# Performance work log

Hardware: AMD Instinct MI355X
Metric: run time of the kernel (lower is better)

Reference implementation:

```python
import math
import jax, jax.numpy as jnp
from jax import lax

D_MODEL = 1024
BATCH = 16
SEQ = 2048
DEPTH = 2

CTX_LEN = 256
GRID_W = 64
Q_BLOCK = 128
ROPE_THETA = 10000.0
EPS = 1e-6
HEAD_DIM = 64
N_BRANCH = 4
BRANCH_WIDTH = 4 * HEAD_DIM
MLA_HEADS = 4
MLA_Q_LORA = 192
MLA_KV_LORA = 128
MLA_NOPE = 64
MLA_ROPE = 32
MLA_V = 64
MLA_QK = MLA_NOPE + MLA_ROPE
NA_HEADS = 4
NA_ROWS = 8
NA_COLS = 16
DIFF_HEADS = 4
DIFF_DIM = 32
GQA_HEADS = 4
GQA_KV_HEADS = 2
D_FF = 4 * D_MODEL
SPLIT_SIZES = (MLA_Q_LORA, MLA_KV_LORA, MLA_ROPE,
               3 * NA_HEADS * HEAD_DIM,
               3 * DIFF_HEADS * 2 * DIFF_DIM,
               (GQA_HEADS + 2 * GQA_KV_HEADS) * HEAD_DIM,
               N_BRANCH * D_MODEL)
IN_COLS = sum(SPLIT_SIZES)


def rmsnorm(x, g):
    xf = x.astype(jnp.float32)
    y = xf * lax.rsqrt(jnp.mean(xf * xf, axis=-1, keepdims=True) + EPS)
    return (y * g.astype(jnp.float32)).astype(x.dtype)


def modulate(h, shift, scale):
    return h * (1.0 + scale) + shift


def split_last(z, sizes):
    parts, start = [], 0
    for n in sizes:
        parts.append(z[..., start:start + n])
        start += n
    return parts


def flat_heads(o):
    return o.reshape(*o.shape[:2], -1)


def rope_tables(rows, cols, rot_dim):
    n = rot_dim // 4
    inv_freq = jnp.power(ROPE_THETA, -jnp.arange(n, dtype=jnp.float32) / n)
    ang_r = rows.astype(jnp.float32)[:, None] * inv_freq
    ang_c = cols.astype(jnp.float32)[:, None] * inv_freq
    ang = jnp.concatenate([ang_r, ang_r, ang_c, ang_c], axis=-1)
    return jnp.cos(ang), jnp.sin(ang)


def apply_rope(t, cos, sin):
    shape = (cos.shape[0],) + (1,) * (t.ndim - 3) + (cos.shape[-1],)
    cos, sin = cos.reshape(shape), sin.reshape(shape)
    t1, t2, t3, t4 = jnp.split(t, 4, axis=-1)
    rot = jnp.concatenate([-t2, t1, -t4, t3], axis=-1)
    return (t * cos + rot * sin).astype(t.dtype)


def sweep_query_blocks(fn, q):
    B, S = q.shape[:2]
    nb = S // Q_BLOCK
    qb = jnp.moveaxis(q.reshape(B, nb, Q_BLOCK, *q.shape[2:]), 1, 0)
    out = lax.map(fn, qb)
    return jnp.moveaxis(out, 0, 1).reshape(B, S, *out.shape[3:])


def gqa_attention(q, k, v):
    B, _, H, d = q.shape
    n_kv = k.shape[2]
    G = H // n_kv
    scale = d ** -0.5

    def block(qb):
        qb = qb.reshape(B, Q_BLOCK, n_kv, G, d)
        s = jnp.einsum('bqngd,bknd->bngqk', qb, k).astype(jnp.float32) * scale
        p = jax.nn.softmax(s, axis=-1).astype(v.dtype)
        o = jnp.einsum('bngqk,bknd->bqngd', p, v)
        return o.reshape(B, Q_BLOCK, H, v.shape[-1])

    return sweep_query_blocks(block, q)


def mla_mixer(zl, zc, rope, g_qa, w_uq, g_kva, w_ukv, g_q, g_k, need_ctx):
    cos, sin = rope

    def queries(cq):
        q = (rmsnorm(cq, g_qa) @ w_uq).reshape(*cq.shape[:2], MLA_HEADS, MLA_QK)
        return rmsnorm(q, g_q)

    def keys_values(ckv, k_rope):
        kv = (rmsnorm(ckv, g_kva) @ w_ukv).reshape(*ckv.shape[:2], MLA_HEADS, MLA_NOPE + MLA_V)
        k_rope = jnp.broadcast_to(k_rope[:, :, None, :], (*k_rope.shape[:2], MLA_HEADS, MLA_ROPE))
        k = jnp.concatenate([kv[..., :MLA_NOPE], k_rope], axis=-1)
        return rmsnorm(k, g_k), kv[..., MLA_NOPE:]

    def rotate(t):
        return jnp.concatenate([t[..., :MLA_NOPE], apply_rope(t[..., MLA_NOPE:], cos, sin)], axis=-1)

    cq, ckv, kr = zl
    cq_c, ckv_c, kr_c = zc
    ql = rotate(queries(cq))
    kl, vl = keys_values(ckv, kr)
    kl = rotate(kl)
    k_ctx, v_ctx = keys_values(ckv_c, kr_c)
    o = gqa_attention(ql, jnp.concatenate([kl, k_ctx], axis=1), jnp.concatenate([vl, v_ctx], axis=1))
    o_c = flat_heads(gqa_attention(queries(cq_c), k_ctx, v_ctx)) if need_ctx else None
    return flat_heads(o), o_c


def na_mixer(zl, zc, g_q, g_k, rpb, need_ctx):
    def qkv(z):
        z = z.reshape(*z.shape[:2], 3, NA_HEADS, HEAD_DIM)
        return rmsnorm(z[:, :, 0], g_q), rmsnorm(z[:, :, 1], g_k), z[:, :, 2]

    ql, kl, vl = qkv(zl)
    qc, k_ctx, v_ctx = qkv(zc)
    B, S = ql.shape[:2]
    n_rows = S // GRID_W
    win_r = min(NA_ROWS, n_rows)
    win_c = NA_COLS
    n_nb = win_r * win_c
    scale = HEAD_DIM ** -0.5

    def to_grid(t):
        return t.reshape(B, n_rows, GRID_W, NA_HEADS, HEAD_DIM)

    k_grid, v_grid = to_grid(kl), to_grid(vl)
    row_start = jnp.clip(jnp.arange(n_rows) - win_r // 2, 0, n_rows - win_r)
    col = jnp.arange(GRID_W)
    col_idx = jnp.clip(col - win_c // 2, 0, GRID_W - win_c)[:, None] + jnp.arange(win_c)
    dc = col_idx - col[:, None] + (NA_COLS - 1)

    def row_block(args):
        q_row, r = args
        r0 = row_start[r]
        k_nb = jnp.take(lax.dynamic_slice_in_dim(k_grid, r0, win_r, axis=1), col_idx, axis=2)
        v_nb = jnp.take(lax.dynamic_slice_in_dim(v_grid, r0, win_r, axis=1), col_idx, axis=2)
        dr = r0 + jnp.arange(win_r) - r + (NA_ROWS - 1)
        bias = rpb[:, dr[:, None, None], dc[None, :, :]].transpose(0, 2, 1, 3)
        s_nb = jnp.einsum('bqhd,brqchd->bhqrc', q_row, k_nb).astype(jnp.float32) * scale + bias.astype(jnp.float32)
        s_ctx = jnp.einsum('bqhd,bkhd->bhqk', q_row, k_ctx).astype(jnp.float32) * scale
        p = jax.nn.softmax(jnp.concatenate([s_nb.reshape(B, NA_HEADS, GRID_W, n_nb), s_ctx], axis=-1), axis=-1)
        p = p.astype(v_nb.dtype)
        p_nb = p[..., :n_nb].reshape(B, NA_HEADS, GRID_W, win_r, win_c)
        return (jnp.einsum('bhqrc,brqchd->bqhd', p_nb, v_nb)
                + jnp.einsum('bhqk,bkhd->bqhd', p[..., n_nb:], v_ctx))

    out = lax.map(row_block, (jnp.moveaxis(to_grid(ql), 1, 0), jnp.arange(n_rows)))
    o = jnp.moveaxis(out, 0, 1).reshape(B, S, NA_HEADS * HEAD_DIM)
    o_c = flat_heads(gqa_attention(qc, k_ctx, v_ctx)) if need_ctx else None
    return o, o_c


def diff_mixer(zl, zc, rope, g_q, g_k, lq1, lk1, lq2, lk2, g_sub, lam_init, need_ctx):
    cos, sin = rope
    width = DIFF_HEADS * 2 * DIFF_DIM

    def qk(z, which, g):
        t = z[..., which * width:(which + 1) * width].reshape(*z.shape[:2], DIFF_HEADS, 2, DIFF_DIM)
        return rmsnorm(t, g)

    def vals(z):
        return z[..., 2 * width:].reshape(*z.shape[:2], DIFF_HEADS, 2 * DIFF_DIM)

    lam = (jnp.exp(jnp.sum(lq1.astype(jnp.float32) * lk1.astype(jnp.float32)))
           - jnp.exp(jnp.sum(lq2.astype(jnp.float32) * lk2.astype(jnp.float32))) + lam_init)
    scale = DIFF_DIM ** -0.5

    def attend(q, k, v):
        def block(qb):
            s = jnp.einsum('bqhmd,bkhmd->bhmqk', qb, k).astype(jnp.float32) * scale
            p = jax.nn.softmax(s, axis=-1)
            p_diff = (p[:, :, 0] - lam * p[:, :, 1]).astype(v.dtype)
            return jnp.einsum('bhqk,bkhd->bqhd', p_diff, v)
        o = rmsnorm(sweep_query_blocks(block, q), g_sub) * (1.0 - lam_init)
        return flat_heads(o)

    ql = apply_rope(qk(zl, 0, g_q), cos, sin)
    kl = apply_rope(qk(zl, 1, g_k), cos, sin)
    vl = vals(zl)
    k_ctx, v_ctx = qk(zc, 1, g_k), vals(zc)
    o = attend(ql, jnp.concatenate([kl, k_ctx], axis=1), jnp.concatenate([vl, v_ctx], axis=1))
    o_c = attend(qk(zc, 0, g_q), k_ctx, v_ctx) if need_ctx else None
    return o, o_c


def gqa_mixer(zl, zc, rope, g_q, g_k, need_ctx):
    cos, sin = rope
    nq, nkv = GQA_HEADS * HEAD_DIM, GQA_KV_HEADS * HEAD_DIM

    def qkv(z):
        q = rmsnorm(z[..., :nq].reshape(*z.shape[:2], GQA_HEADS, HEAD_DIM), g_q)
        k = rmsnorm(z[..., nq:nq + nkv].reshape(*z.shape[:2], GQA_KV_HEADS, HEAD_DIM), g_k)
        v = z[..., nq + nkv:].reshape(*z.shape[:2], GQA_KV_HEADS, HEAD_DIM)
        return q, k, v

    ql, kl, vl = qkv(zl)
    qc, k_ctx, v_ctx = qkv(zc)
    ql, kl = apply_rope(ql, cos, sin), apply_rope(kl, cos, sin)
    o = gqa_attention(ql, jnp.concatenate([kl, k_ctx], axis=1), jnp.concatenate([vl, v_ctx], axis=1))
    o_c = flat_heads(gqa_attention(qc, k_ctx, v_ctx)) if need_ctx else None
    return flat_heads(o), o_c


def merge_branches(branches, z_gate, w_branch, w_out):
    o = jnp.stack(branches, axis=2)
    proj = jnp.einsum('bsnw,nwd->bsnd', o, w_branch)
    gate = jax.nn.sigmoid(z_gate.reshape(*z_gate.shape[:2], N_BRANCH, D_MODEL))
    return jnp.sum(gate * proj, axis=2) @ w_out


def sq_relu_mlp(h, w_up, w_down):
    return jnp.square(jax.nn.relu(h @ w_up)) @ w_down


def setup_inputs(seed: int = 0) -> dict:
    key = jax.random.key(seed)
    k = jax.random.split(key, 31)
    L, D = DEPTH, D_MODEL

    def nrm(i, shape, scale):
        return scale * jax.random.normal(k[i], shape, jnp.float32)

    def gain(i, shape):
        return 1.0 + nrm(i, shape, 0.1)

    return {
        'x': nrm(0, (BATCH, SEQ, D), 1.0),
        'c': nrm(1, (BATCH, D), 1.0),
        'ctx': nrm(2, (BATCH, CTX_LEN, D), 1.0),
        'c_ctx': nrm(3, (D,), 1.0),
        'w_ada': nrm(4, (L, D, 6 * D), 0.5 * D ** -0.5),
        'b_ada': nrm(5, (L, 6 * D), 0.02),
        'g_norm1': gain(6, (L, D)),
        'g_norm2': gain(7, (L, D)),
        'w_in': nrm(8, (L, D, IN_COLS), D ** -0.5),
        'g_mla_qa': gain(9, (L, MLA_Q_LORA)),
        'w_mla_uq': nrm(10, (L, MLA_Q_LORA, MLA_HEADS * MLA_QK), MLA_Q_LORA ** -0.5),
        'g_mla_kva': gain(11, (L, MLA_KV_LORA)),
        'w_mla_ukv': nrm(12, (L, MLA_KV_LORA, MLA_HEADS * (MLA_NOPE + MLA_V)), MLA_KV_LORA ** -0.5),
        'g_mla_q': gain(13, (L, MLA_QK)),
        'g_mla_k': gain(14, (L, MLA_QK)),
        'g_na_q': gain(15, (L, HEAD_DIM)),
        'g_na_k': gain(16, (L, HEAD_DIM)),
        'na_rpb': nrm(17, (L, NA_HEADS, 2 * NA_ROWS - 1, 2 * NA_COLS - 1), 0.02),
        'g_diff_q': gain(18, (L, DIFF_DIM)),
        'g_diff_k': gain(19, (L, DIFF_DIM)),
        'diff_lq1': nrm(20, (L, DIFF_DIM), 0.1),
        'diff_lk1': nrm(21, (L, DIFF_DIM), 0.1),
        'diff_lq2': nrm(22, (L, DIFF_DIM), 0.1),
        'diff_lk2': nrm(23, (L, DIFF_DIM), 0.1),
        'g_diff_sub': gain(24, (L, 2 * DIFF_DIM)),
        'g_gqa_q': gain(25, (L, HEAD_DIM)),
        'g_gqa_k': gain(26, (L, HEAD_DIM)),
        'w_branch': nrm(27, (L, N_BRANCH, BRANCH_WIDTH, D), BRANCH_WIDTH ** -0.5),
        'w_out': nrm(28, (L, D, D), D ** -0.5),
        'w_up': nrm(29, (L, D, D_FF), D ** -0.5),
# ... rest of the reference not shown
```

## Files before the change

### kernel.hip

```cpp
#include <hip/hip_runtime.h>
#include <hip/hip_cooperative_groups.h>
#include <cstdio>
namespace cg = cooperative_groups;

typedef _Float16 half_t;
typedef __attribute__((ext_vector_type(8))) _Float16 h8;
typedef __attribute__((ext_vector_type(4))) _Float16 h4;
typedef __attribute__((ext_vector_type(4))) float f4;
typedef __attribute__((ext_vector_type(16))) float f16v;

#define DI __device__ __forceinline__
#define LAS __attribute__((address_space(3)))

constexpr int NB = 16, SEQ = 2048, CTX = 256, TOK = 2304, NTOK = NB * TOK;
constexpr float LOG2E = 1.4426950408889634f;
constexpr float EPS = 1e-6f;

constexpr int NQK = 2048;
constexpr int NVT = 768;
constexpr int ZS = 576;
constexpr size_t W_QK = 0;
constexpr size_t W_V = W_QK + (size_t)NQK * 1024;
constexpr size_t W_GATE = W_V + (size_t)NVT * 1024;
constexpr size_t W_BR = W_GATE + (size_t)4096 * 1024;
constexpr size_t W_OUT = W_BR + (size_t)4 * 1024 * 256;
constexpr size_t W_UP = W_OUT + (size_t)1024 * 1024;
constexpr size_t W_DOWN = W_UP + (size_t)4096 * 1024;
constexpr size_t W_UQ = W_DOWN + (size_t)1024 * 4096;
constexpr size_t W_UK = W_UQ + (size_t)512 * 256;
constexpr size_t W_UV = W_UK + (size_t)256 * 256;
constexpr size_t W_LAYER = W_UV + (size_t)256 * 256;

constexpr size_t al256(size_t x) { return (x + 255) & ~(size_t)255; }
constexpr size_t OFF_BAR = 0;
constexpr size_t OFF_W = 16384;
constexpr size_t OFF_MOD = al256(OFF_W + 2 * W_LAYER * 2);
constexpr size_t OFF_XC = al256(OFF_MOD + (size_t)2 * 17 * 6144 * 4);
constexpr size_t OFF_H = al256(OFF_XC + (size_t)NB * CTX * 1024 * 4);
constexpr size_t OFF_BIG = al256(OFF_H + (size_t)NTOK * 1024 * 2);
constexpr size_t B_O = 0;
constexpr size_t B_QM = B_O + (size_t)NTOK * 1024;
constexpr size_t B_KM = B_QM + (size_t)NTOK * 384;
constexpr size_t B_VTM = B_KM + (size_t)NTOK * 384;
constexpr size_t B_QNA = B_VTM + (size_t)NTOK * 256;
constexpr size_t B_KNA = B_QNA + (size_t)NTOK * 256;
constexpr size_t B_VTNA = B_KNA + (size_t)NTOK * 256;
constexpr size_t B_QDF = B_VTNA + (size_t)NTOK * 256;
constexpr size_t B_KDF = B_QDF + (size_t)NTOK * 256;
constexpr size_t B_VTDF = B_KDF + (size_t)NTOK * 256;
constexpr size_t B_QG = B_VTDF + (size_t)NTOK * 256;
constexpr size_t B_KG = B_QG + (size_t)NTOK * 256;
constexpr size_t B_VTG = B_KG + (size_t)NTOK * 128;
constexpr size_t B_ZMLA = B_VTG + (size_t)NTOK * 128;
constexpr size_t B_END = B_ZMLA + (size_t)NTOK * ZS;
constexpr size_t B_M = B_O + (size_t)NTOK * 1024;
constexpr size_t GSLAB = (size_t)64 * 256 * 4096;
constexpr size_t B_G0 = B_M + (size_t)NTOK * 1024;
constexpr size_t B_P5END = B_G0 + GSLAB;
constexpr size_t B_U = 0;
constexpr size_t B_MAX = B_END > B_P5END ? B_END : B_P5END;
constexpr size_t WS_NEED = OFF_BIG + B_MAX * 2;
static_assert(B_MAX >= (size_t)NTOK * 4096, "u must fit");
static_assert(WS_NEED <= (size_t)536870912, "workspace budget");

constexpr int NTHR = 512, NWAVE = 8;
constexpr int GEMM_LDS = 131072;
constexpr int SMEM_BYTES = GEMM_LDS + 16;

struct Params {
  const float *x, *c, *ctx, *c_ctx, *w_ada, *b_ada, *g_norm1, *g_norm2, *w_in;
  const float *g_mla_qa, *w_mla_uq, *g_mla_kva, *w_mla_ukv, *g_mla_q, *g_mla_k;
  const float *g_na_q, *g_na_k, *na_rpb;
  const float *g_diff_q, *g_diff_k, *lq1, *lk1, *lq2, *lk2, *g_diff_sub;
  const float *g_gqa_q, *g_gqa_k, *w_branch, *w_out, *w_up, *w_down;
  float* out;
  char* ws;
};


typedef const Params __attribute__((address_space(4))) * KPtr;
DI KPtr kp() {
  KPtr q = (KPtr)__builtin_amdgcn_kernarg_segment_ptr();
  asm volatile("" : "+s"(q));
  return q;
}

DI int tid_opaque(int wv_) {
  unsigned z = 0u;
  asm volatile("" : "+v"(z));
  int t = (wv_ << 6) | (int)__builtin_amdgcn_mbcnt_hi(~0u, __builtin_amdgcn_mbcnt_lo(~0u, z));
  asm volatile("" : "+v"(t));
  return t;
}

DI float wave_sum(float v) {
#pragma unroll
  for (int o = 32; o > 0; o >>= 1) v += __shfl_xor(v, o);
  return v;
}

#define XB_TMO      128
#define XB_XCNT(j)  (256  + 64 * (j))
#define XB_XSUB(j)  (1280 + 64 * (j))
#define XB_XGEN(j)  (2304 + 64 * (j))
#define XB_TOP      3328
#define XB_TOPGEN   3392
#define XCD_BAR_WORDS 3456
#define XB_SPIN_CAP (1u << 22)
DI unsigned xb_ld(unsigned* p) { return __hip_atomic_load(p, __ATOMIC_RELAXED, __HIP_MEMORY_SCOPE_AGENT); }
DI unsigned xb_add(unsigned* p, unsigned v) { return __hip_atomic_fetch_add(p, v, __ATOMIC_RELAXED, __HIP_MEMORY_SCOPE_AGENT); }
DI unsigned xb_xcc_id() { return (unsigned)__builtin_amdgcn_s_getreg((3 << 11) | 20) & 0xFu; }
#define XB_SPIN(cond, bar) do { unsigned _sp = 0; while (cond) { __builtin_amdgcn_s_sleep(1); \
    if ((++_sp & 255u) == 0u) { if (xb_ld(&(bar)[XB_TMO])) break; if (_sp > XB_SPIN_CAP) { atomicAdd(&(bar)[XB_TMO], 1u); break; } } } } while (0)
DI void xcd_barrier_post(unsigned* bar, int wv_) {
// ... 61 lines not shown
    const int kq = tid >> 6, nn = tid & 63;
    float acc[17];
#pragma unroll
    for (int b = 0; b < 17; ++b) acc[b] = 0.f;
    const float* wp = p->w_ada + (size_t)l * 1024 * 6144 + (size_t)(kq * 128) * 6144 + n0 + nn;
    const float* sp = sil + kq * 128;
#pragma unroll 4
    for (int k = 0; k < 128; ++k) {
      const float wv = wp[(size_t)k * 6144];
#pragma unroll
      for (int b = 0; b < 17; ++b) acc[b] += sp[b * 1024 + k] * wv;
    }
    __syncthreads();
    float* red = (float*)smem;
#pragma unroll
    for (int b = 0; b < 17; ++b) red[(kq * 17 + b) * 64 + nn] = acc[b];
    __syncthreads();
    for (int idx = tid; idx < 17 * 64; idx += NTHR) {
      float s = p->b_ada[l * 6144 + n0 + (idx & 63)];
#pragma unroll
      for (int q = 0; q < 8; ++q) s += red[q * 17 * 64 + idx];
      mods[((size_t)l * 17 + (idx >> 6)) * 6144 + n0 + (idx & 63)] = s;
    }
  }
  __syncthreads();
}

DI void tconv_job(const float* src, int ld, int c0, int K, int Kvalid, int Nvalid, int Npad, half_t* dst, int& base,
                  float* tile, int wv_) {
  const int nnt = Npad / 64, tot = (K / 64) * nnt;
  const int G = gridDim.x;
  const int start = (int)((blockIdx.x + G - (base % G)) % G);
  const int tid_ = tid_opaque(wv_);
  const int tx = tid_ & 63, ty = tid_ >> 6;
  for (int t = start; t < tot; t += G) {
    const int kt = t / nnt, nt = t % nnt;
    __syncthreads();
#pragma unroll 4
    for (int i = 0; i < 8; ++i) {
      const int k = i * 8 + ty, n = nt * 64 + tx;
      tile[k * 65 + tx] = (n < Nvalid && kt * 64 + k < Kvalid) ? src[(size_t)(kt * 64 + k) * ld + c0 + n] : 0.f;
    }
    __syncthreads();
#pragma unroll 4
    for (int i = 0; i < 8; ++i) {
      const int n = i * 8 + ty;
      dst[(size_t)(nt * 64 + n) * K + kt * 64 + tx] = (half_t)tile[tx * 65 + n];
    }
  }
  base += tot;
}

DI void phase_norm(const float* xl, const float* xc, const float* gam, const float* mods_l, int sh_off,
                   int sc_off, half_t* h, bool skip_ctx, int wv_) {
  const int tid_ = tid_opaque(wv_);
  const int wave = tid_ >> 6, lane = tid_ & 63;
  for (int g = blockIdx.x * NWAVE + wave; g < NTOK; g += gridDim.x * NWAVE) {
    const int b = g / TOK, t = g - b * TOK;
    const bool isctx = t >= SEQ;
    if (isctx && skip_ctx) continue;
    const float* src = isctx ? xc + ((size_t)b * CTX + (t - SEQ)) * 1024 : xl + ((size_t)b * SEQ + t) * 1024;
    const float* mod = mods_l + (size_t)(isctx ? 16 : b) * 6144;
    float4 v[4];
    float ss = 0.f;
#pragma unroll
    for (int i = 0; i < 4; ++i) {
      v[i] = *(const float4*)(src + i * 256 + lane * 4);
      ss += v[i].x * v[i].x + v[i].y * v[i].y + v[i].z * v[i].z + v[i].w * v[i].w;
    }
    ss = wave_sum(ss);
    const float rstd = rsqrtf(ss * (1.f / 1024.f) + EPS);
#pragma unroll
    for (int i = 0; i < 4; ++i) {
      const int col = i * 256 + lane * 4;
      const float4 gg = *(const float4*)(gam + col);
      const float4 sc = *(const float4*)(mod + sc_off + col);
      const float4 sh = *(const float4*)(mod + sh_off + col);
      h4 o;
      o[0] = (half_t)(v[i].x * rstd * gg.x * (1.f + sc.x) + sh.x);
      o[1] = (half_t)(v[i].y * rstd * gg.y * (1.f + sc.y) + sh.y);
      o[2] = (half_t)(v[i].z * rstd * gg.z * (1.f + sc.z) + sh.z);
      o[3] = (half_t)(v[i].w * rstd * gg.w * (1.f + sc.w) + sh.w);
      *(h4*)(h + (size_t)g * 1024 + col) = o;
    }
  }
}

constexpr int BK = 64, HALF = 128, HTB = HALF * BK * 2;
DI int lds_byte(int r, int c) { const int st = (r >> 4) * 2 + (c >> 5), rr = r & 15, cc = c & 31, ob = rr * 64 + cc * 2; return st * 1024 + (ob ^ (((ob >> 9) & 1) << 5)); }
DI void stage_rc(int b, int& R, int& C) { const int st = b / 1024, sb = b % 1024, swz = sb ^ (((sb >> 9) & 1) << 5); R = (st >> 1) * 16 + swz / 64; C = (st & 1) * 32 + (swz % 64) / 2; }
DI int perm32(int rho) { const int n = rho >> 4, i = rho & 15; return 8 * (i >> 2) + 4 * n + (i & 3); }

struct GUnit { const char* A; const char* B; int nt, pm, pn, aux; };

DI bool tile_map(int L, int nM, int nN, int& pm, int& pn) {
  const int nwg = nM * nN;
  if (L >= nwg) return false;
  int wgid = L;
  { const int q = nwg / 8, r = nwg % 8, xcd = wgid % 8, off = wgid / 8; wgid = (xcd < r ? xcd * (q + 1) : r * (q + 1) + (xcd - r) * q) + off; }
  const int nig = 8 * nN, gid = wgid / nig, fm = gid * 8, gsz = (nM - fm) < 8 ? (nM - fm) : 8;
  pm = fm + ((wgid % nig) % gsz); pn = (wgid % nig) / gsz;
  return true;
}

template <bool PERM, class Sched, class Epi>
DI void gemm256(LAS unsigned char* lds, const Sched& S, const Epi& E, int wv_) {
  const int tid = tid_opaque(wv_), wid = __builtin_amdgcn_readfirstlane(tid >> 6), lane = tid & 63, wr = wid >> 2, wc = wid & 3, fr = lane & 15, fq = lane >> 4;
  unsigned cvA0, cvA1, cvB0, cvB1;
  { int R, C;
    stage_rc(tid * 16, R, C); cvA0 = (unsigned)R * S.lda2 + C * 2; cvB0 = (unsigned)(PERM ? ((R & ~31) + perm32(R & 31)) : R) * S.ldb2 + C * 2;
    stage_rc(tid * 16 + 8192, R, C); cvA1 = (unsigned)R * S.lda2 + C * 2; cvB1 = (unsigned)(PERM ? ((R & ~31) + perm32(R & 31)) : R) * S.ldb2 + C * 2; }
  const size_t chA = (size_t)HALF * S.lda2, chB = (size_t)HALF * S.ldb2;
  const size_t kstep = (size_t)(BK * 2);
  const unsigned ldsw = (unsigned)wid * 1024u;
  const int aoff = lds_byte(wr * 64 + fr, fq * 8), boff = lds_byte(wc * 32 + fr, fq * 8);
#define G_SA(b, h) (((b) * 2 + (h)) * HTB)
#define G_SB(b, h) ((4 + (b) * 2 + (h)) * HTB)
#define G_STAGE(bufoff, gbase, v0, v1) do { \
    __builtin_amdgcn_global_load_lds((const unsigned*)((const char*)(gbase) + (v0)), (LAS unsigned*)(lds + (bufoff) + ldsw), 16, 0, 0); \
    __builtin_amdgcn_global_load_lds((const unsigned*)((const char*)(gbase) + (v1)), (LAS unsigned*)(lds + (bufoff) + ldsw + 8192), 16, 0, 0); } while (0)
#define G_LDA(dst, b, h) do { _Pragma("unroll") for (int m = 0; m < 4; ++m) _Pragma("unroll") for (int k = 0; k < 2; ++k) dst[m][k] = *(const LAS h8*)(lds + G_SA(b, h) + aoff + m * 2048 + k * 1024); } while (0)
#define G_LDB(dst, b, h) do { _Pragma("unroll") for (int n = 0; n < 2; ++n) _Pragma("unroll") for (int k = 0; k < 2; ++k) dst[n][k] = *(const LAS h8*)(lds + G_SB(b, h) + boff + n * 2048 + k * 1024); } while (0)
#define G_MMA(ai, bj, At, Bt) do { __builtin_amdgcn_s_setprio(1); _Pragma("unroll") for (int m = 0; m < 4; ++m) _Pragma("unroll") for (int n = 0; n < 2; ++n) _Pragma("unroll") for (int k = 0; k < 2; ++k) \
    acc[ai][bj][m][n] = __builtin_amdgcn_mfma_f32_16x16x32_f16(Bt[n][k], At[m][k], acc[ai][bj][m][n], 0, 0, 0); __builtin_amdgcn_s_setprio(0); } while (0)
#define G_WAIT_V(n) asm volatile("s_waitcnt vmcnt(" #n ")" ::: "memory")
#define G_WAIT_L(n) asm volatile("s_waitcnt lgkmcnt(" #n ")" ::: "memory")
#define G_BAR __builtin_amdgcn_s_barrier()
#define G_SCHED __builtin_amdgcn_sched_barrier(0)
  GUnit cur, nxt;
  int ui = 0;
  if (!S.next(0, cur)) return;
  f4 acc[2][2][4][2];
#pragma unroll
  for (int a = 0; a < 2; ++a)
#pragma unroll
    for (int b = 0; b < 2; ++b)
#pragma unroll
      for (int m = 0; m < 4; ++m)
#pragma unroll
        for (int n = 0; n < 2; ++n) acc[a][b][m][n] = f4{0.f, 0.f, 0.f, 0.f};
  h8 At[4][2], B0[2][2], B1[2][2];
  const char* cA = cur.A;
  const char* cB = cur.B;
  G_STAGE(G_SB(0, 0), cB, cvB0, cvB1); G_STAGE(G_SA(0, 0), cA, cvA0, cvA1); G_STAGE(G_SB(0, 1), cB + chB, cvB0, cvB1); G_STAGE(G_SA(0, 1), cA + chA, cvA0, cvA1);
  if (wr == 1) G_BAR;
  G_WAIT_V(4); G_BAR;
// ... 144 lines not shown
};
struct SchedMlaV {
  const half_t* Wl; const half_t* zmla; int G, c;
  static constexpr unsigned lda2 = 512, ldb2 = ZS * 2;
  DI bool next(int i, GUnit& u) const {
    const int L = i * G + c;
    if (L >= 144) return false;
    u.nt = 4; u.pm = 0; u.pn = L;
    u.A = (const char*)(Wl + W_UV);
    u.B = (const char*)(zmla + 256 + (size_t)u.pn * 256 * ZS); u.aux = 2;
    return true;
  }
};
struct EpiMla {
  half_t* big;
  DI void operator()(const f4 (&acc)[2][2][4][2], const GUnit& u, int wr, int wc, int fr, int fq) const {
    if (u.aux < 2) {
      const int g0 = u.pm * 256, b = g0 / TOK, t0 = g0 - b * TOK + wr * 64;
      const unsigned lo = (unsigned)(fr * 96 + 8 * fq) * 2u;
#pragma unroll
      for (int bj = 0; bj < 2; ++bj) {
        const int cb = u.pn * 256 + bj * 128 + wc * 32;
        half_t* ptr;
        if (u.aux == 0) {
          if (cb >= 384) continue;
          const int hh = cb / 96, dd = cb - hh * 96;
          ptr = big + B_QM + (size_t)(b * 4 + hh) * TOK * 96 + dd;
        } else {
          ptr = big + B_KM + (size_t)(b * 4 + (cb >> 6)) * TOK * 96 + (cb & 63);
        }
        char* rb = (char*)(ptr + (size_t)t0 * 96);
#pragma unroll
        for (int ai = 0; ai < 2; ++ai)
#pragma unroll
          for (int m = 0; m < 4; ++m)
            *(h8*)(rb + (size_t)((ai * 128 + m * 16) * 96) * 2 + lo) = pack8(acc[ai][bj][m][0], acc[ai][bj][m][1]);
      }
    } else {
      const int g0 = u.pn * 256, b = g0 / TOK, t0 = g0 - b * TOK;
      char* vt = (char*)(big + B_VTM + (size_t)b * 4 * 64 * TOK + (size_t)(wr * 64) * TOK + t0 + wc * 32);
      const unsigned lo = (unsigned)(fr * TOK + 8 * fq) * 2u;
#pragma unroll
      for (int ai = 0; ai < 2; ++ai)
#pragma unroll
        for (int m = 0; m < 4; ++m)
#pragma unroll
          for (int bj = 0; bj < 2; ++bj)
            *(h8*)(vt + ((size_t)(ai * 128 + m * 16) * TOK + bj * 128) * 2 + lo) = pack8(acc[ai][bj][m][0], acc[ai][bj][m][1]);
    }
  }
};

struct SchedRows {
  const half_t* A; const half_t* B; int K, nM, nN, G, c; bool skip_ctx; unsigned lda2, ldb2;
  DI bool next(int i, GUnit& u) const {
    if (!tile_map(i * G + c, nM, nN, u.pm, u.pn)) return false;
    u.A = (const char*)(A + (size_t)row0_of(u.pm, skip_ctx) * K); u.B = (const char*)(B + (size_t)u.pn * 256 * K);
    u.nt = K >> 6; u.aux = 0;
    return true;
  }
};
struct EpiResid {
  const float* xl_src; const float* xc_src; float* xl_dst; float* xc_dst; const float* mods_l; int gt_off; bool skip_ctx;
  DI void operator()(const f4 (&acc)[2][2][4][2], const GUnit& u, int wr, int wc, int fr, int fq) const {
    const int g0 = row0_of(u.pm, skip_ctx), b = g0 / TOK, t0 = g0 - b * TOK;
    const bool isctx = t0 >= SEQ;
    const int col0 = u.pn * 256 + wc * 32;
    const size_t rowoff = (size_t)(wr * 64) * 1024 + col0;
    const char* src = (const char*)((isctx ? xc_src + ((size_t)b * CTX + (t0 - SEQ)) * 1024 : xl_src + ((size_t)b * SEQ + t0) * 1024) + rowoff);
    char* dst = (char*)((isctx ? xc_dst + ((size_t)b * CTX + (t0 - SEQ)) * 1024 : xl_dst + ((size_t)b * SEQ + t0) * 1024) + rowoff);
    const char* gt = (const char*)(mods_l + (size_t)(isctx ? 16 : b) * 6144 + gt_off + col0);
    const unsigned lo = (unsigned)(fr * 1024 + 4 * fq) * 4u, glo = (unsigned)(4 * fq) * 4u;
    f4 gv[2][2];
#pragma unroll
    for (int bj = 0; bj < 2; ++bj)
#pragma unroll
      for (int n = 0; n < 2; ++n) gv[bj][n] = *(const f4*)(gt + (bj * 128 + n * 16) * 4 + glo);
#pragma unroll
    for (int ai = 0; ai < 2; ++ai)
#pragma unroll
      for (int m = 0; m < 4; ++m)
#pragma unroll
        for (int bj = 0; bj < 2; ++bj)
#pragma unroll
          for (int n = 0; n < 2; ++n) {
            const size_t uo = ((size_t)(ai * 128 + m * 16) * 1024 + bj * 128 + n * 16) * 4;
            const f4 xv = *(const f4*)(src + uo + lo);
            *(f4*)(dst + uo + lo) = xv + gv[bj][n] * acc[ai][bj][m][n];
          }
  }
};
struct EpiUp {
  half_t* ubuf; bool skip_ctx;
  DI void operator()(const f4 (&acc)[2][2][4][2], const GUnit& u, int wr, int wc, int fr, int fq) const {
    const int g0 = row0_of(u.pm, skip_ctx);
    char* rb = (char*)(ubuf + (size_t)(g0 + wr * 64) * 4096 + u.pn * 256 + wc * 32);
    const unsigned lo = (unsigned)(fr * 4096 + 8 * fq) * 2u;
#pragma unroll
    for (int ai = 0; ai < 2; ++ai)
#pragma unroll
      for (int m = 0; m < 4; ++m)
#pragma unroll
        for (int bj = 0; bj < 2; ++bj) {
          f4 a = acc[ai][bj][m][0], c = acc[ai][bj][m][1];
#pragma unroll
          for (int j = 0; j < 4; ++j) { a[j] = fmaxf(a[j], 0.f); a[j] *= a[j]; c[j] = fmaxf(c[j], 0.f); c[j] *= c[j]; }
          *(h8*)(rb + ((size_t)(ai * 128 + m * 16) * 4096 + bj * 128) * 2 + lo) = pack8(a, c);
        }
  }
};

template <int DLEN, int LPR, int ROPE, bool KR>
DI void norm_rows(half_t* base, int stride, int nrows, const float* gain, float oscale, const half_t* zmla, int wv_) {
  const int tid_ = tid_opaque(wv_);
  const int lane = tid_ & 63, wave = tid_ >> 6;
  constexpr int RPW = 64 / LPR;
  const int s = lane % LPR, sub = lane / LPR;
  const bool active = s * 8 < DLEN;
  float gn[8];
#pragma unroll
  for (int i = 0; i < 8; ++i) gn[i] = active ? gain[s * 8 + i] : 0.f;
  for (int r0 = (blockIdx.x * NWAVE + wave) * RPW; r0 < nrows; r0 += gridDim.x * NWAVE * RPW) {
    const int rho = r0 + sub;
    const int t = rho % TOK;
    half_t* ptr = base + (size_t)rho * stride + s * 8;
    const half_t* src = ptr;
    if (KR && s >= 8) {
      const int b = rho / (4 * TOK);
      src = zmla + ((size_t)b * TOK + t) * ZS + 512 + (s - 8) * 8;
    }
    float f[8];
    float ss = 0.f;
    if (active) {
      const h8 v = *(const h8*)src;
#pragma unroll
      for (int i = 0; i < 8; ++i) { f[i] = (float)v[i]; ss += f[i] * f[i]; }
    } else {
#pragma unroll
      for (int i = 0; i < 8; ++i) f[i] = 0.f;
    }
#pragma unroll
    for (int o = LPR / 2; o > 0; o >>= 1) ss += __shfl_xor(ss, o);
    const float rstd = rsqrtf(ss * (1.f / DLEN) + EPS);
#pragma unroll
    for (int i = 0; i < 8; ++i) f[i] = f[i] * rstd * gn[i];
    if (ROPE != 0) {
// ... 77 lines not shown
      vreg = *(const uint4*)(vg + k1);
    }
    const half_t* ksm = (const half_t*)(smem + (it & 1) * ATT_STAGE) + r * KSTR + h * 8;
    const half_t* vsm = (const half_t*)(smem + (it & 1) * ATT_STAGE + ATT_VOFF) + r * VSTR + h * 4;
    const bool masked = NA && it < seg0_tiles;
    const int krow = k0 >> 6;
    const bool need = active && (!masked || (krow >= r0w && krow < r0w + 8));
    if (need) {
#pragma unroll 1
      for (int st = 0; st < 2; ++st) {
        f16v S[NQG];
#pragma unroll
        for (int qg = 0; qg < NQG; ++qg)
#pragma unroll
          for (int i = 0; i < 16; ++i) S[qg][i] = 0.f;
#pragma unroll
        for (int ks = 0; ks < NKS; ++ks) {
          const h8 kf = *(const h8*)(ksm + (st * 32) * KSTR + ks * 16);
#pragma unroll
          for (int qg = 0; qg < NQG; ++qg) S[qg] = __builtin_amdgcn_mfma_f32_32x32x16_f16(kf, qf[qg][ks], S[qg], 0, 0, 0);
        }
        if (masked) {
          const int cb = st * 32;
          const int dr = krow - rq + 7;
#pragma unroll
          for (int qg = 0; qg < NQG; ++qg) {
            const int qc = qg * 32 + r;
            const int cs = min(max(qc - 8, 0), 48);
#pragma unroll
            for (int i = 0; i < 16; ++i) {
              const int c = cb + (i & 3) + 8 * (i >> 2) + 4 * h;
              const bool valid = (c >= cs) && (c < cs + 16);
              float bias = 0.f;
              if (valid) bias = rpb_h[dr * 31 + (c - qc + 15)] * LOG2E;
              S[qg][i] = valid ? S[qg][i] + bias : -1e30f;
            }
          }
        }
        h4 vf[2][2][2];
#pragma unroll
        for (int dvt = 0; dvt < 2; ++dvt)
#pragma unroll
          for (int sx = 0; sx < 2; ++sx)
#pragma unroll
            for (int hf = 0; hf < 2; ++hf) vf[dvt][sx][hf] = *(const h4*)(vsm + (dvt * 32) * VSTR + st * 32 + sx * 16 + hf * 8);
#pragma unroll
        for (int qg = 0; qg < NQG; ++qg) {
          h8 P[2];
          float mx = S[qg][0];
#pragma unroll
          for (int i = 1; i < 16; ++i) mx = fmaxf(mx, S[qg][i]);
          mx = fmaxf(mx, __shfl_xor(mx, 32));
          const float mn = fmaxf(mrun[qg], mx);
          const float alpha = __builtin_amdgcn_exp2f(mrun[qg] - mn);
          mrun[qg] = mn;
          float rs = 0.f;
#pragma unroll
          for (int i = 0; i < 16; ++i) {
            float pv = __builtin_amdgcn_exp2f(S[qg][i] - mn);
            if (NA) pv = (S[qg][i] <= -1e29f) ? 0.f : pv;
            rs += pv;
            P[i >> 3][i & 7] = (half_t)pv;
          }
          lrun[qg] = lrun[qg] * alpha + rs;
#pragma unroll
          for (int dvt = 0; dvt < 2; ++dvt) {
#pragma unroll
            for (int i = 0; i < 16; ++i) O[dvt][qg][i] *= alpha;
#pragma unroll
            for (int sx = 0; sx < 2; ++sx) {
              const h8 va = __builtin_shufflevector(vf[dvt][sx][0], vf[dvt][sx][1], 0, 1, 2, 3, 4, 5, 6, 7);
              O[dvt][qg] = __builtin_amdgcn_mfma_f32_32x32x16_f16(va, P[sx], O[dvt][qg], 0, 0, 0);
            }
          }
        }
      }
    }
    if (more) {
      char* nb = smem + ((it + 1) & 1) * ATT_STAGE;
      if (kc0 < KCH) *(uint4*)((half_t*)nb + ks0) = kreg0;
      if (DQ == 96 && kc1 < KCH) *(uint4*)((half_t*)nb + ks1) = kreg1;
      *(uint4*)((half_t*)(nb + ATT_VOFF) + vs0) = vreg;
    }
    __syncthreads();
  }
#pragma unroll
  for (int qg = 0; qg < NQG; ++qg) {
    const float lt = lrun[qg] + __shfl_xor(lrun[qg], 32);
    const float inv = 1.f / lt;
#pragma unroll
    for (int dvt = 0; dvt < 2; ++dvt)
#pragma unroll
      for (int i = 0; i < 16; ++i) O[dvt][qg][i] *= inv;
  }
}

template <int NQG>
DI void store_o(const f16v (&O)[2][NQG], half_t* orow0  , int lane) {
  const int r = lane & 31, h = lane >> 5;
#pragma unroll
  for (int qg = 0; qg < NQG; ++qg)
#pragma unroll
    for (int dvt = 0; dvt < 2; ++dvt)
#pragma unroll
      for (int c = 0; c < 4; ++c) {
        h4 o;
#pragma unroll
        for (int j = 0; j < 4; ++j) o[j] = (half_t)O[dvt][qg][4 * c + j];
        *(h4*)(orow0 + (size_t)(qg * 32 + r) * 1024 + dvt * 32 + 8 * c + 4 * h) = o;
      }
}

DI void phase_attn(int l, half_t* big, bool need_ctx, char* smem, int wv_) {
  const KPtr p = kp();
  const int wave = wv_;
  const int NQB = need_ctx ? 5 : 4;
  half_t* obuf = big + B_O;
  const float lam_init = 0.8f - 0.6f * expf(-0.3f * (float)l);
  float lam;
  {
    float d1 = 0.f, d2 = 0.f;
// ... 111 lines not shown
        }
  }
};
struct SchedProj {
  const half_t* obuf; const half_t* Wl; int pm0, cnt, G, c, mode;
  static constexpr unsigned lda2 = 2048, ldb2 = 512;
  DI bool next(int i, GUnit& u) const {
    int pm, pn;
    if (!tile_map((i >> 2) * G + c, cnt, 4, pm, pn)) return false;
    const int br = i & 3;
    u.pm = pm0 + pm; u.pn = pn; u.nt = 4; u.aux = br;
    u.A = (const char*)(obuf + (size_t)row0_of(u.pm, mode) * 1024 + br * 256);
    u.B = (const char*)(Wl + W_BR + (size_t)(br * 1024 + pn * 256) * 256);
    return true;
  }
};
struct EpiProj {
  const half_t* gb; half_t* mbuf; int pm0, mode;
  DI void operator()(const f4 (&acc)[2][2][4][2], const GUnit& u, int wr, int wc, int fr, int fq) const {
    const int br = u.aux;
    const char* gp = (const char*)(gb + (size_t)((u.pm - pm0) * 256 + wr * 64) * 4096 + br * 1024 + u.pn * 256 + wc * 32);
    char* mp = (char*)(mbuf + (size_t)(row0_of(u.pm, mode) + wr * 64) * 1024 + u.pn * 256 + wc * 32);
    const unsigned glo = (unsigned)(fr * 4096 + 8 * fq) * 2u, mlo = (unsigned)(fr * 1024 + 8 * fq) * 2u;
#pragma unroll
    for (int ai = 0; ai < 2; ++ai)
#pragma unroll
      for (int m = 0; m < 4; ++m)
#pragma unroll
        for (int bj = 0; bj < 2; ++bj) {
          const h8 g = *(const h8*)(gp + ((size_t)(ai * 128 + m * 16) * 4096 + bj * 128) * 2 + glo);
          char* ma = mp + ((size_t)(ai * 128 + m * 16) * 1024 + bj * 128) * 2 + mlo;
          f4 a = acc[ai][bj][m][0], c = acc[ai][bj][m][1];
#pragma unroll
          for (int j = 0; j < 4; ++j) { a[j] *= (float)g[j]; c[j] *= (float)g[4 + j]; }
          if (br > 0) {
            const h8 pv = *(const h8*)ma;
#pragma unroll
            for (int j = 0; j < 4; ++j) { a[j] += (float)pv[j]; c[j] += (float)pv[4 + j]; }
          }
          *(h8*)ma = pack8(a, c);
        }
  }
};

__global__ void __launch_bounds__(NTHR) hybrid_block_megakernel(Params p) {
  __shared__ __attribute__((aligned(16))) char smem[SMEM_BYTES];
  char* ws = kp()->ws;
  if (ws == nullptr) cg::this_grid().sync();
  half_t* W = (half_t*)(ws + OFF_W);
  float* mods = (float*)(ws + OFF_MOD);
  float* xc = (float*)(ws + OFF_XC);
  half_t* hbuf = (half_t*)(ws + OFF_H);
  half_t* big = (half_t*)(ws + OFF_BIG);
  LAS unsigned char* lds = (LAS unsigned char*)smem;
  const int G = gridDim.x, cblk = blockIdx.x;

  const int wv_ = __builtin_amdgcn_readfirstlane((int)threadIdx.x >> 6);
  volatile LAS unsigned* st = (volatile LAS unsigned*)(lds + GEMM_LDS);
  if (threadIdx.x < 4) st[threadIdx.x] = 0u;
  __syncthreads();
  xcd_barrier_post((unsigned*)(ws + OFF_BAR), wv_);

  phase_mods(mods, smem, wv_);
  {
    int base = 0;
    float* tile = (float*)smem;
    for (int l = 0; l < 2; ++l) {
      half_t* Wl = W + (size_t)l * W_LAYER;
      const float* win = kp()->w_in + (size_t)l * 1024 * 6496;
      tconv_job(win, 6496, 0, 1024, 1024, 192, 256, Wl + W_QK, base, tile, wv_);
      tconv_job(win, 6496, 192, 1024, 1024, 128, 256, Wl + W_QK + (size_t)256 * 1024, base, tile, wv_);
      tconv_job(win, 6496, 320, 1024, 1024, 32, 64, Wl + W_QK + (size_t)512 * 1024, base, tile, wv_);
      tconv_job(win, 6496, 352, 1024, 1024, 256, 256, Wl + W_QK + (size_t)576 * 1024, base, tile, wv_);
      tconv_job(win, 6496, 608, 1024, 1024, 256, 256, Wl + W_QK + (size_t)832 * 1024, base, tile, wv_);
      tconv_job(win, 6496, 1120, 1024, 1024, 256, 256, Wl + W_QK + (size_t)1088 * 1024, base, tile, wv_);
      tconv_job(win, 6496, 1376, 1024, 1024, 256, 256, Wl + W_QK + (size_t)1344 * 1024, base, tile, wv_);
      tconv_job(win, 6496, 1888, 1024, 1024, 256, 256, Wl + W_QK + (size_t)1600 * 1024, base, tile, wv_);
      tconv_job(win, 6496, 2144, 1024, 1024, 128, 192, Wl + W_QK + (size_t)1856 * 1024, base, tile, wv_);
      tconv_job(win, 6496, 864, 1024, 1024, 256, 256, Wl + W_V, base, tile, wv_);
      tconv_job(win, 6496, 1632, 1024, 1024, 256, 256, Wl + W_V + (size_t)256 * 1024, base, tile, wv_);
      tconv_job(win, 6496, 2272, 1024, 1024, 128, 256, Wl + W_V + (size_t)512 * 1024, base, tile, wv_);
      tconv_job(win, 6496, 2400, 1024, 1024, 4096, 4096, Wl + W_GATE, base, tile, wv_);
      for (int br = 0; br < 4; ++br)
        tconv_job(kp()->w_branch + ((size_t)l * 4 + br) * 256 * 1024, 1024, 0, 256, 256, 1024, 1024, Wl + W_BR + (size_t)br * 1024 * 256, base, tile, wv_);
      tconv_job(kp()->w_out + (size_t)l * 1024 * 1024, 1024, 0, 1024, 1024, 1024, 1024, Wl + W_OUT, base, tile, wv_);
      tconv_job(kp()->w_up + (size_t)l * 1024 * 4096, 4096, 0, 1024, 1024, 4096, 4096, Wl + W_UP, base, tile, wv_);
      tconv_job(kp()->w_down + (size_t)l * 4096 * 1024, 1024, 0, 4096, 4096, 1024, 1024, Wl + W_DOWN, base, tile, wv_);
      tconv_job(kp()->w_mla_uq + (size_t)l * 192 * 384, 384, 0, 256, 192, 384, 512, Wl + W_UQ, base, tile, wv_);
      for (int hh = 0; hh < 4; ++hh) {
        tconv_job(kp()->w_mla_ukv + (size_t)l * 128 * 512, 512, hh * 128, 256, 128, 64, 64, Wl + W_UK + (size_t)hh * 64 * 256, base, tile, wv_);
        tconv_job(kp()->w_mla_ukv + (size_t)l * 128 * 512, 512, hh * 128 + 64, 256, 128, 64, 64, Wl + W_UV + (size_t)hh * 64 * 256, base, tile, wv_);
      }
    }
  }
  xcd_barrier(ws, lds, wv_);

  for (int l = 0; l < 2; ++l) {
    const bool need_ctx = (l == 0);
    const bool skip_ctx = !need_ctx;
    const half_t* Wl = W + (size_t)l * W_LAYER;
    const float* mods_l = mods + (size_t)l * 17 * 6144;
    const float* xl_src = (l == 0) ? kp()->x : kp()->out;
    const float* xc_src = (l == 0) ? kp()->ctx : xc;
    const int nrt = skip_ctx ? 128 : 144;

    phase_norm(xl_src, xc_src, kp()->g_norm1 + l * 1024, mods_l, 0, 1024, hbuf, false, wv_);
    xcd_barrier(ws, lds, wv_);
    {
      SchedInproj S{hbuf, Wl, G, cblk};
      EpiInproj E{big};
      gemm256<true>(lds, S, E, wv_);
    }
    xcd_barrier(ws, lds, wv_);
    {
      half_t* zmla = big + B_ZMLA;
      norm_rows<192, 32, 0, false>(zmla, ZS, NTOK, kp()->g_mla_qa + l * 192, 1.f, nullptr, wv_);
      norm_rows<128, 16, 0, false>(zmla + 256, ZS, NTOK, kp()->g_mla_kva + l * 128, 1.f, nullptr, wv_);
      norm_rows<64, 8, 0, false>(big + B_QNA, 64, NTOK * 4, kp()->g_na_q + l * 64, 0.125f * LOG2E, nullptr, wv_);
      norm_rows<64, 8, 0, false>(big + B_KNA, 64, NTOK * 4, kp()->g_na_k + l * 64, 1.f, nullptr, wv_);
      norm_rows<32, 4, 32, false>(big + B_QDF, 32, NTOK * 8, kp()->g_diff_q + l * 32, 0.17677669529663687f * LOG2E, nullptr, wv_);
      norm_rows<32, 4, 32, false>(big + B_KDF, 32, NTOK * 8, kp()->g_diff_k + l * 32, 1.f, nullptr, wv_);
      norm_rows<64, 8, 64, false>(big + B_QG, 64, NTOK * 4, kp()->g_gqa_q + l * 64, 0.125f * LOG2E, nullptr, wv_);
      norm_rows<64, 8, 64, false>(big + B_KG, 64, NTOK * 2, kp()->g_gqa_k + l * 64, 1.f, nullptr, wv_);
    }
    xcd_barrier(ws, lds, wv_);
    {
      SchedMlaQK S{Wl, big + B_ZMLA, G, cblk};
      EpiMla E{big};
      gemm256<true>(lds, S, E, wv_);
      SchedMlaV S2{Wl, big + B_ZMLA, G, cblk};
      gemm256<true>(lds, S2, E, wv_);
    }
    xcd_barrier(ws, lds, wv_);
    norm_rows<96, 16, 32, false>(big + B_QM, 96, NTOK * 4, kp()->g_mla_q + l * 96, 0.10206207261596575f * LOG2E, nullptr, wv_);
    norm_rows<96, 16, 32, true>(big + B_KM, 96, NTOK * 4, kp()->g_mla_k + l * 96, 1.f, big + B_ZMLA, wv_);
    xcd_barrier(ws, lds, wv_);
    phase_attn(l, big, need_ctx, smem, wv_);
    xcd_barrier(ws, lds, wv_);
    {
      const int nsp = need_ctx ? 3 : 2;
      for (int j = 0; j < nsp; ++j) {
        const int mode = (j < 2) ? 1 : 2, pm0 = (j < 2) ? j * 64 : 0, cnt = (j < 2) ? 64 : 16;
        {
          SchedGate S{hbuf, Wl, pm0, cnt, G, cblk, mode};
          EpiGate E{big + B_G0, pm0};
          gemm256<true>(lds, S, E, wv_);
        }
        xcd_barrier(ws, lds, wv_);
        {
          SchedProj S{big + B_O, Wl, pm0, cnt, G, cblk, mode};
          EpiProj E{big + B_G0, big + B_M, pm0, mode};
          gemm256<true>(lds, S, E, wv_);
        }
        xcd_barrier(ws, lds, wv_);
      }
    }
    {
      SchedRows S{big + B_M, Wl + W_OUT, 1024, nrt, 4, G, cblk, skip_ctx, 2048u, 2048u};
      EpiResid E{xl_src, xc_src, kp()->out, xc, mods_l, 2048, skip_ctx};
      gemm256<false>(lds, S, E, wv_);
    }
    xcd_barrier(ws, lds, wv_);
    phase_norm(kp()->out, xc, kp()->g_norm2 + l * 1024, mods_l, 3072, 4096, hbuf, skip_ctx, wv_);
    xcd_barrier(ws, lds, wv_);
    {
      SchedRows S{hbuf, Wl + W_UP, 1024, nrt, 16, G, cblk, skip_ctx, 2048u, 2048u};
      EpiUp E{big + B_U, skip_ctx};
      gemm256<true>(lds, S, E, wv_);
    }
    xcd_barrier(ws, lds, wv_);
    {
      SchedRows S{big + B_U, Wl + W_DOWN, 4096, nrt, 4, G, cblk, skip_ctx, 8192u, 8192u};
      EpiResid E{kp()->out, xc, kp()->out, xc, mods_l, 5120, skip_ctx};
      gemm256<false>(lds, S, E, wv_);
    }
    if (l == 0) xcd_barrier(ws, lds, wv_);
  }
}

extern "C" void kernel_launch(void* const* d_in, const int* in_sizes, int n_in, void* d_out, int out_size, void* d_ws,
                              size_t ws_size, hipStream_t stream) {
  static int grid_blocks = 0;
  if (!grid_blocks) {
    int dev = 0, cus = 0, per_cu = 0;
    (void)hipGetDevice(&dev);
    (void)hipDeviceGetAttribute(&cus, hipDeviceAttributeMultiprocessorCount, dev);
    (void)hipOccupancyMaxActiveBlocksPerMultiprocessor(&per_cu, hybrid_block_megakernel, NTHR, 0);
    if (per_cu < 1) fprintf(stderr, "occupancy query returned %d\n", per_cu);
    grid_blocks = cus;
  }
  if (ws_size < WS_NEED) fprintf(stderr, "workspace too small: %zu < %zu\n", ws_size, (size_t)WS_NEED);
  (void)hipMemsetAsync((char*)d_ws + OFF_BAR, 0, XCD_BAR_WORDS * 4, stream);
  Params p{};
  const float** pf = (const float**)&p;
  for (int i = 0; i < 31; ++i) pf[i] = (const float*)d_in[i];
  p.out = (float*)d_out;
  p.ws = (char*)d_ws;
  void* args[] = {&p};
  hipError_t e = hipLaunchCooperativeKernel((void*)hybrid_block_megakernel, dim3(grid_blocks), dim3(NTHR), args, 0, stream);
  if (e != hipSuccess) fprintf(stderr, "cooperative launch failed: %s (grid %d)\n", hipGetErrorString(e), grid_blocks);
}
```

Before: 5.307 ms.

## Split-K the context-token residual GEMMs and skip redundant flash-softmax rescales

Context-row tiles of the out-projection and MLP down-projection GEMMs are split four ways along K. Each slice writes gated partial sums to a new fp32 buffer, and the following norm phase adds them back onto the context residual stream. This spreads the small context workload across more workgroups to reduce tail imbalance, at the cost of extra global traffic and a larger workspace. Separately, the attention inner loop now rescales O and l only when some lane's running max actually increases, detected with a wave ballot, which avoids the exp and multiplies on most iterations.

```diff
diff --git a/kernel.hip b/kernel.hip
--- a/kernel.hip
+++ b/kernel.hip
@@ -59,7 +59,9 @@
 constexpr size_t B_P5END = B_G0 + GSLAB;
 constexpr size_t B_U = 0;
 constexpr size_t B_MAX = B_END > B_P5END ? B_END : B_P5END;
-constexpr size_t WS_NEED = OFF_BIG + B_MAX * 2;
+constexpr size_t OFF_PART = OFF_BIG + (size_t)NTOK * 4096 * 2;
+constexpr size_t WS_NEED = (OFF_BIG + B_MAX * 2) > (OFF_PART + (size_t)4 * NB * CTX * 1024 * 4) ? (OFF_BIG + B_MAX * 2) : (OFF_PART + (size_t)4 * NB * CTX * 1024 * 4);
+static_assert(B_P5END * 2 <= (size_t)NTOK * 4096 * 2, "merge buffers must end before the partial buffer");
 static_assert(B_MAX >= (size_t)NTOK * 4096, "u must fit");
 static_assert(WS_NEED <= (size_t)536870912, "workspace budget");
 
@@ -227,7 +229,7 @@
 }
 
 DI void phase_norm(const float* xl, const float* xc, const float* gam, const float* mods_l, int sh_off,
-                   int sc_off, half_t* h, bool skip_ctx, int wv_) {
+                   int sc_off, half_t* h, bool skip_ctx, const float* part, float* xc_store, int wv_) {
   const int tid_ = tid_opaque(wv_);
   const int wave = tid_ >> 6, lane = tid_ & 63;
   for (int g = blockIdx.x * NWAVE + wave; g < NTOK; g += gridDim.x * NWAVE) {
@@ -242,6 +244,20 @@
     for (int i = 0; i < 4; ++i) {
       v[i] = *(const float4*)(src + i * 256 + lane * 4);
       ss += v[i].x * v[i].x + v[i].y * v[i].y + v[i].z * v[i].z + v[i].w * v[i].w;
+    }
+    if (isctx && part != nullptr) {
+      const size_t ro = ((size_t)b * CTX + (t - SEQ)) * 1024;
+      ss = 0.f;
+#pragma unroll
+      for (int i = 0; i < 4; ++i) {
+#pragma unroll
+        for (int ks = 0; ks < 4; ++ks) {
+          const float4 pv = *(const float4*)(part + (size_t)ks * NB * CTX * 1024 + ro + i * 256 + lane * 4);
+          v[i].x += pv.x; v[i].y += pv.y; v[i].z += pv.z; v[i].w += pv.w;
+        }
+        ss += v[i].x * v[i].x + v[i].y * v[i].y + v[i].z * v[i].z + v[i].w * v[i].w;
+        if (xc_store != nullptr) *(float4*)(xc_store + ro + i * 256 + lane * 4) = v[i];
+      }
     }
     ss = wave_sum(ss);
     const float rstd = rsqrtf(ss * (1.f / 1024.f) + EPS);
@@ -266,7 +282,7 @@
 DI void stage_rc(int b, int& R, int& C) { const int st = b / 1024, sb = b % 1024, swz = sb ^ (((sb >> 9) & 1) << 5); R = (st >> 1) * 16 + swz / 64; C = (st & 1) * 32 + (swz % 64) / 2; }
 DI int perm32(int rho) { const int n = rho >> 4, i = rho & 15; return 8 * (i >> 2) + 4 * n + (i & 3); }
 
-struct GUnit { const char* A; const char* B; int nt, pm, pn, aux; };
+struct GUnit { const char* A; const char* B; int nt, pm, pn, aux, ks; };
 
 DI bool tile_map(int L, int nM, int nN, int& pm, int& pn) {
   const int nwg = nM * nN;
@@ -517,23 +533,43 @@
 };
 
 struct SchedRows {
-  const half_t* A; const half_t* B; int K, nM, nN, G, c; bool skip_ctx; unsigned lda2, ldb2;
+  const half_t* A; const half_t* B; int K, nM, nN, G, c; int mode; unsigned lda2, ldb2;
   DI bool next(int i, GUnit& u) const {
     if (!tile_map(i * G + c, nM, nN, u.pm, u.pn)) return false;
-    u.A = (const char*)(A + (size_t)row0_of(u.pm, skip_ctx) * K); u.B = (const char*)(B + (size_t)u.pn * 256 * K);
+    u.A = (const char*)(A + (size_t)row0_of(u.pm, mode) * K); u.B = (const char*)(B + (size_t)u.pn * 256 * K);
     u.nt = K >> 6; u.aux = 0;
     return true;
   }
 };
+struct SchedResid {
+  const half_t* A; const half_t* B; int K, nN, nctx, G, c; unsigned lda2, ldb2;
+  DI bool next(int i, GUnit& u) const {
+    const int L = i * G + c, nfull = 128 * nN;
+    if (L < nfull) {
+      tile_map(L, 128, nN, u.pm, u.pn);
+      u.A = (const char*)(A + (size_t)row0_of(u.pm, 1) * K); u.B = (const char*)(B + (size_t)u.pn * 256 * K);
+      u.nt = K >> 6; u.aux = 0;
+      return true;
+    }
+    const int L2 = L - nfull;
+    if (L2 >= nctx * nN * 4) return false;
+    const int ks = L2 & 3, t = L2 >> 2;
+    u.pm = t / nN; u.pn = t - u.pm * nN;
+    const int kq = K >> 2;
+    u.A = (const char*)(A + (size_t)row0_of(u.pm, 2) * K + ks * kq); u.B = (const char*)(B + (size_t)u.pn * 256 * K + ks * kq);
+    u.nt = kq >> 6; u.aux = 1; u.ks = ks;
+    return true;
+  }
+};
 struct EpiResid {
-  const float* xl_src; const float* xc_src; float* xl_dst; float* xc_dst; const float* mods_l; int gt_off; bool skip_ctx;
+  const float* xl_src; float* xl_dst; float* part; const float* mods_l; int gt_off;
   DI void operator()(const f4 (&acc)[2][2][4][2], const GUnit& u, int wr, int wc, int fr, int fq) const {
-    const int g0 = row0_of(u.pm, skip_ctx), b = g0 / TOK, t0 = g0 - b * TOK;
-    const bool isctx = t0 >= SEQ;
+    const bool isctx = u.aux == 1;
+    const int g0 = row0_of(u.pm, isctx ? 2 : 1), b = g0 / TOK, t0 = g0 - b * TOK;
     const int col0 = u.pn * 256 + wc * 32;
     const size_t rowoff = (size_t)(wr * 64) * 1024 + col0;
-    const char* src = (const char*)((isctx ? xc_src + ((size_t)b * CTX + (t0 - SEQ)) * 1024 : xl_src + ((size_t)b * SEQ + t0) * 1024) + rowoff);
-    char* dst = (char*)((isctx ? xc_dst + ((size_t)b * CTX + (t0 - SEQ)) * 1024 : xl_dst + ((size_t)b * SEQ + t0) * 1024) + rowoff);
+    const char* src = (const char*)(xl_src + ((size_t)b * SEQ + (isctx ? 0 : t0)) * 1024 + rowoff);
+    char* dst = (char*)(xl_dst + ((size_t)b * SEQ + (isctx ? 0 : t0)) * 1024 + rowoff);
     const char* gt = (const char*)(mods_l + (size_t)(isctx ? 16 : b) * 6144 + gt_off + col0);
     const unsigned lo = (unsigned)(fr * 1024 + 4 * fq) * 4u, glo = (unsigned)(4 * fq) * 4u;
     f4 gv[2][2];
@@ -541,22 +577,35 @@
     for (int bj = 0; bj < 2; ++bj)
 #pragma unroll
       for (int n = 0; n < 2; ++n) gv[bj][n] = *(const f4*)(gt + (bj * 128 + n * 16) * 4 + glo);
-#pragma unroll
-    for (int ai = 0; ai < 2; ++ai)
-#pragma unroll
-      for (int m = 0; m < 4; ++m)
-#pragma unroll
-        for (int bj = 0; bj < 2; ++bj)
-#pragma unroll
-          for (int n = 0; n < 2; ++n) {
-            const size_t uo = ((size_t)(ai * 128 + m * 16) * 1024 + bj * 128 + n * 16) * 4;
-            const f4 xv = *(const f4*)(src + uo + lo);
-            *(f4*)(dst + uo + lo) = xv + gv[bj][n] * acc[ai][bj][m][n];
-          }
+    if (!isctx) {
+#pragma unroll
+      for (int ai = 0; ai < 2; ++ai)
+#pragma unroll
+        for (int m = 0; m < 4; ++m)
+#pragma unroll
+          for (int bj = 0; bj < 2; ++bj)
+#pragma unroll
+            for (int n = 0; n < 2; ++n) {
+              const size_t uo = ((size_t)(ai * 128 + m * 16) * 1024 + bj * 128 + n * 16) * 4;
+              const f4 xv = *(const f4*)(src + uo + lo);
+              *(f4*)(dst + uo + lo) = xv + gv[bj][n] * acc[ai][bj][m][n];
+            }
+    } else {
+      char* pp = (char*)(part + ((size_t)u.ks * NB * CTX + (size_t)b * CTX + (t0 - SEQ) + wr * 64) * 1024 + col0);
+#pragma unroll
+      for (int ai = 0; ai < 2; ++ai)
+#pragma unroll
+        for (int m = 0; m < 4; ++m)
+#pragma unroll
+          for (int bj = 0; bj < 2; ++bj)
+#pragma unroll
+            for (int n = 0; n < 2; ++n)
+              *(f4*)(pp + ((size_t)(ai * 128 + m * 16) * 1024 + bj * 128 + n * 16) * 4 + lo) = gv[bj][n] * acc[ai][bj][m][n];
+    }
   }
 };
 struct EpiUp {
-  half_t* ubuf; bool skip_ctx;
+  half_t* ubuf; int skip_ctx;
   DI void operator()(const f4 (&acc)[2][2][4][2], const GUnit& u, int wr, int wc, int fr, int fq) const {
     const int g0 = row0_of(u.pm, skip_ctx);
     char* rb = (char*)(ubuf + (size_t)(g0 + wr * 64) * 4096 + u.pn * 256 + wc * 32);
@@ -740,8 +789,15 @@
           for (int i = 1; i < 16; ++i) mx = fmaxf(mx, S[qg][i]);
           mx = fmaxf(mx, __shfl_xor(mx, 32));
           const float mn = fmaxf(mrun[qg], mx);
-          const float alpha = __builtin_amdgcn_exp2f(mrun[qg] - mn);
-          mrun[qg] = mn;
+          if (__builtin_amdgcn_ballot_w64(mn > mrun[qg]) != 0ull) {
+            const float alpha = __builtin_amdgcn_exp2f(mrun[qg] - mn);
+            lrun[qg] *= alpha;
+#pragma unroll
+            for (int dvt = 0; dvt < 2; ++dvt)
+#pragma unroll
+              for (int i = 0; i < 16; ++i) O[dvt][qg][i] *= alpha;
+            mrun[qg] = mn;
+          }
           float rs = 0.f;
 #pragma unroll
           for (int i = 0; i < 16; ++i) {
@@ -750,11 +806,9 @@
             rs += pv;
             P[i >> 3][i & 7] = (half_t)pv;
           }
-          lrun[qg] = lrun[qg] * alpha + rs;
+          lrun[qg] += rs;
 #pragma unroll
           for (int dvt = 0; dvt < 2; ++dvt) {
-#pragma unroll
-            for (int i = 0; i < 16; ++i) O[dvt][qg][i] *= alpha;
 #pragma unroll
             for (int sx = 0; sx < 2; ++sx) {
               const h8 va = __builtin_shufflevector(vf[dvt][sx][0], vf[dvt][sx][1], 0, 1, 2, 3, 4, 5, 6, 7);
@@ -972,6 +1026,7 @@
   float* xc = (float*)(ws + OFF_XC);
   half_t* hbuf = (half_t*)(ws + OFF_H);
   half_t* big = (half_t*)(ws + OFF_BIG);
+  float* part = (float*)(ws + OFF_PART);
   LAS unsigned char* lds = (LAS unsigned char*)smem;
   const int G = gridDim.x, cblk = blockIdx.x;
 
@@ -1024,7 +1079,7 @@
     const float* xc_src = (l == 0) ? kp()->ctx : xc;
     const int nrt = skip_ctx ? 128 : 144;
 
-    phase_norm(xl_src, xc_src, kp()->g_norm1 + l * 1024, mods_l, 0, 1024, hbuf, false, wv_);
+    phase_norm(xl_src, xc_src, kp()->g_norm1 + l * 1024, mods_l, 0, 1024, hbuf, false, (l == 1) ? part : nullptr, nullptr, wv_);
     xcd_barrier(ws, lds, wv_);
     {
       SchedInproj S{hbuf, Wl, G, cblk};
@@ -1076,22 +1131,22 @@
       }
     }
     {
-      SchedRows S{big + B_M, Wl + W_OUT, 1024, nrt, 4, G, cblk, skip_ctx, 2048u, 2048u};
-      EpiResid E{xl_src, xc_src, kp()->out, xc, mods_l, 2048, skip_ctx};
+      SchedResid S{big + B_M, Wl + W_OUT, 1024, 4, need_ctx ? 16 : 0, G, cblk, 2048u, 2048u};
+      EpiResid E{xl_src, kp()->out, part, mods_l, 2048};
       gemm256<false>(lds, S, E, wv_);
     }
     xcd_barrier(ws, lds, wv_);
-    phase_norm(kp()->out, xc, kp()->g_norm2 + l * 1024, mods_l, 3072, 4096, hbuf, skip_ctx, wv_);
+    phase_norm(kp()->out, xc_src, kp()->g_norm2 + l * 1024, mods_l, 3072, 4096, hbuf, skip_ctx, need_ctx ? part : nullptr, need_ctx ? xc : nullptr, wv_);
     xcd_barrier(ws, lds, wv_);
     {
-      SchedRows S{hbuf, Wl + W_UP, 1024, nrt, 16, G, cblk, skip_ctx, 2048u, 2048u};
-      EpiUp E{big + B_U, skip_ctx};
+      SchedRows S{hbuf, Wl + W_UP, 1024, nrt, 16, G, cblk, skip_ctx ? 1 : 0, 2048u, 2048u};
+      EpiUp E{big + B_U, skip_ctx ? 1 : 0};
       gemm256<true>(lds, S, E, wv_);
     }
     xcd_barrier(ws, lds, wv_);
     {
-      SchedRows S{big + B_U, Wl + W_DOWN, 4096, nrt, 4, G, cblk, skip_ctx, 8192u, 8192u};
-      EpiResid E{kp()->out, xc, kp()->out, xc, mods_l, 5120, skip_ctx};
+      SchedResid S{big + B_U, Wl + W_DOWN, 4096, 4, need_ctx ? 16 : 0, G, cblk, 8192u, 8192u};
+      EpiResid E{kp()->out, kp()->out, part, mods_l, 5120};
       gemm256<false>(lds, S, E, wv_);
     }
     if (l == 0) xcd_barrier(ws, lds, wv_);
```

Result: no change. 5.234 ms (-1.4%).
